# Kernel optimization log

Measured on AMD Instinct MI355X. Metric: run time of the kernel, lower is better.

Reference implementation:

```python
"""Hybrid bidirectional encoder trunk (Hymba-style parallel head groups).

Each layer: RMSNorm -> one combined input projection whose columns are split
between a multi-head latent attention group (low-rank q / kv compression plus a
decoupled shared rotary key, DeepSeek-V3 style) and a grouped-query attention
group (per-head RMS-normalised q/k, 2-D axial rotary over a GRID_W-wide token
grid, Flux / Qwen-Image style). Both groups attend bidirectionally over all
positions, swept in 128-query blocks. Each group output is RMS-normalised, the
two are concatenated and sent through one output projection, then added to the
residual. A squared-ReLU MLP follows (pre-RMSNorm, residual add). 16 learned
meta tokens are prepended before layer 0 and dropped after the final RMSNorm.

Inputs:  x_prompt (BATCH, SEQ, D_MODEL), x_sample (DEC_BATCH, DEC_SEQ, D_MODEL)
Outputs: (y_prompt (BATCH, SEQ, D_MODEL), y_sample (DEC_BATCH, DEC_SEQ, D_MODEL))
"""
import jax, jax.numpy as jnp
from jax import lax
import numpy as np

D_MODEL = 1024
BATCH = 2
SEQ = 16384
DEPTH = 2
DEC_BATCH = 4
DEC_SEQ = 8192

N_META = 16
GRID_W = 64
Q_BLOCK = 128
ROPE_THETA = 10000.0
NORM_EPS = 1e-6

MLA_HEADS = 8
MLA_Q_LORA = 384
MLA_KV_LORA = 256
MLA_NOPE = 64
MLA_ROPE = 32
MLA_V = 64
MLA_QK = MLA_NOPE + MLA_ROPE
MLA_OUT = MLA_HEADS * MLA_V

GQA_HEADS = 8
GQA_KV_HEADS = 2
GQA_GROUP = GQA_HEADS // GQA_KV_HEADS
GQA_HEAD_DIM = 64
GQA_AXIS_DIM = GQA_HEAD_DIM // 2
GQA_OUT = GQA_HEADS * GQA_HEAD_DIM

MIX_WIDTH = MLA_OUT + GQA_OUT
D_FF = 4 * D_MODEL

IN_SIZES = (MLA_Q_LORA, MLA_KV_LORA, MLA_ROPE,
            GQA_HEADS * GQA_HEAD_DIM, GQA_KV_HEADS * GQA_HEAD_DIM, GQA_KV_HEADS * GQA_HEAD_DIM)
IN_COLS = sum(IN_SIZES)
IN_OFFSETS = tuple(int(v) for v in np.cumsum(IN_SIZES)[:-1])


def rms_norm(x, g):
    xf = x.astype(jnp.float32)
    y = xf * lax.rsqrt(jnp.mean(xf * xf, axis=-1, keepdims=True) + NORM_EPS)
    return (y * g.astype(jnp.float32)).astype(x.dtype)


def inv_freq(dim):
    return 1.0 / (ROPE_THETA ** (jnp.arange(0, dim, 2, dtype=jnp.float32) / dim))


def cos_sin(ang):
    a = jnp.concatenate([ang, ang], axis=-1)
    return jnp.cos(a), jnp.sin(a)


def apply_rope(x, cos, sin):
    half = x.shape[-1] // 2
    x1, x2 = x[..., :half], x[..., half:]
    rot = jnp.concatenate([-x2, x1], axis=-1)
    c = cos[None, :, None, :].astype(x.dtype)
    s = sin[None, :, None, :].astype(x.dtype)
    return x * c + rot * s


def apply_axial_rope(x, row_cs, col_cs):
    xr = apply_rope(x[..., :GQA_AXIS_DIM], *row_cs)
    xc = apply_rope(x[..., GQA_AXIS_DIM:], *col_cs)
    return jnp.concatenate([xr, xc], axis=-1)


def block_attention(q, k, v, scale):
    """Bidirectional softmax attention over all keys, 128-query blocks.
    q: (B, L, Hk, G, D); k: (B, L, Hk, D); v: (B, L, Hk, Dv) -> (B, L, Hk, G, Dv).
    The N_META leading meta queries form their own leading block."""
    B, L, Hk, G, D = q.shape
    n = L - N_META
    nb = n // Q_BLOCK

    def attend(qb):
        s = jnp.einsum('bqhgd,bkhd->bhgqk', qb, k).astype(jnp.float32) * scale
        p = jax.nn.softmax(s, axis=-1).astype(v.dtype)
        return jnp.einsum('bhgqk,bkhe->bqhge', p, v)

    o_meta = attend(q[:, :N_META])
    qr = q[:, N_META:].reshape(B, nb, Q_BLOCK, Hk, G, D)
    qr = jnp.moveaxis(qr, 1, 0)
    o_real = lax.map(attend, qr)
    o_real = jnp.moveaxis(o_real, 0, 1).reshape(B, n, Hk, G, v.shape[-1])
    return jnp.concatenate([o_meta, o_real], axis=1)


def encoder_layer(x, mla_cs, row_cs, col_cs, attn_norm_g, w_in, q_a_norm_g, w_q_b,
                  kv_a_norm_g, w_kv_b, gqa_q_norm_g, gqa_k_norm_g, mla_out_norm_g,
                  gqa_out_norm_g, w_out, mlp_norm_g, w_up, w_down):
    B, L, _ = x.shape
    h = rms_norm(x, attn_norm_g)
    proj = h @ w_in
    c_q, c_kv, k_rope, gq, gk, gv = jnp.split(proj, IN_OFFSETS, axis=-1)

    q = (rms_norm(c_q, q_a_norm_g) @ w_q_b).reshape(B, L, MLA_HEADS, MLA_QK)
    q_pe = apply_rope(q[..., MLA_NOPE:], *mla_cs)
    q_mla = jnp.concatenate([q[..., :MLA_NOPE], q_pe], axis=-1)[:, :, :, None, :]
    kv = (rms_norm(c_kv, kv_a_norm_g) @ w_kv_b).reshape(B, L, MLA_HEADS, MLA_NOPE + MLA_V)
    k_nope, v_mla = kv[..., :MLA_NOPE], kv[..., MLA_NOPE:]
    k_pe = apply_rope(k_rope[:, :, None, :], *mla_cs)
    k_mla = jnp.concatenate(
        [k_nope, jnp.broadcast_to(k_pe, (B, L, MLA_HEADS, MLA_ROPE))], axis=-1)
    o_mla = block_attention(q_mla, k_mla, v_mla, MLA_QK ** -0.5).reshape(B, L, MLA_OUT)

    gq = rms_norm(gq.reshape(B, L, GQA_HEADS, GQA_HEAD_DIM), gqa_q_norm_g)
    gk = rms_norm(gk.reshape(B, L, GQA_KV_HEADS, GQA_HEAD_DIM), gqa_k_norm_g)
    gv = gv.reshape(B, L, GQA_KV_HEADS, GQA_HEAD_DIM)
    gq = apply_axial_rope(gq, row_cs, col_cs).reshape(B, L, GQA_KV_HEADS, GQA_GROUP, GQA_HEAD_DIM)
    gk = apply_axial_rope(gk, row_cs, col_cs)
    o_gqa = block_attention(gq, gk, gv, GQA_HEAD_DIM ** -0.5).reshape(B, L, GQA_OUT)

    mixed = jnp.concatenate([rms_norm(o_mla, mla_out_norm_g),
                             rms_norm(o_gqa, gqa_out_norm_g)], axis=-1) @ w_out
    x = x + mixed

    u = rms_norm(x, mlp_norm_g) @ w_up
    return x + jnp.square(jax.nn.relu(u)) @ w_down


def run_trunk(x, meta_tokens, attn_norm_g, w_in, q_a_norm_g, w_q_b, kv_a_norm_g, w_kv_b,
              gqa_q_norm_g, gqa_k_norm_g, mla_out_norm_g, gqa_out_norm_g, w_out,
              mlp_norm_g, w_up, w_down, final_norm_g):
    B, n, _ = x.shape
    L = n + N_META
    meta = jnp.broadcast_to(meta_tokens.astype(x.dtype)[None], (B, N_META, D_MODEL))
    h = jnp.concatenate([meta, x], axis=1)

    pos = jnp.arange(L, dtype=jnp.float32)
    mla_cs = cos_sin(pos[:, None] * inv_freq(MLA_ROPE)[None, :])

    rows_n = n // GRID_W
    t_rows = jnp.repeat(jnp.arange(rows_n, dtype=jnp.float32), GRID_W)
    t_cols = jnp.tile(jnp.arange(GRID_W, dtype=jnp.float32), rows_n)
    zeros = jnp.zeros((N_META,), jnp.float32)
    f_ax = inv_freq(GQA_AXIS_DIM)
    row_cs = cos_sin(jnp.concatenate([zeros, t_rows])[:, None] * f_ax[None, :])
    col_cs = cos_sin(jnp.concatenate([zeros, t_cols])[:, None] * f_ax[None, :])

    for l in range(DEPTH):
        h = encoder_layer(h, mla_cs, row_cs, col_cs, attn_norm_g[l], w_in[l], q_a_norm_g[l],
                          w_q_b[l], kv_a_norm_g[l], w_kv_b[l], gqa_q_norm_g[l],
                          gqa_k_norm_g[l], mla_out_norm_g[l], gqa_out_norm_g[l], w_out[l],
                          mlp_norm_g[l], w_up[l], w_down[l])
    h = rms_norm(h, final_norm_g)
    return h[:, N_META:]


def setup_inputs(seed: int = 0) -> dict:
    key = jax.random.key(seed)
    ks = jax.random.split(key, 20)
    f32 = jnp.float32

    def w(k, shape, fan_in):
        return jax.random.normal(k, shape, f32) * (fan_in ** -0.5)

    def gain(k, shape):
        return 1.0 + 0.1 * jax.random.normal(k, shape, f32)

    return {
        "x_prompt": jax.random.normal(ks[0], (BATCH, SEQ, D_MODEL), f32),
        "x_sample": jax.random.normal(ks[1], (DEC_BATCH, DEC_SEQ, D_MODEL), f32),
        "meta_tokens": jax.random.normal(ks[2], (N_META, D_MODEL), f32),
        "attn_norm_g": gain(ks[3], (DEPTH, D_MODEL)),
        "w_in": w(ks[4], (DEPTH, D_MODEL, IN_COLS), D_MODEL),
        "q_a_norm_g": gain(ks[5], (DEPTH, MLA_Q_LORA)),
        "w_q_b": w(ks[6], (DEPTH, MLA_Q_LORA, MLA_HEADS * MLA_QK), MLA_Q_LORA),
        "kv_a_norm_g": gain(ks[7], (DEPTH, MLA_KV_LORA)),
        "w_kv_b": w(ks[8], (DEPTH, MLA_KV_LORA, MLA_HEADS * (MLA_NOPE + MLA_V)), MLA_KV_LORA),
        "gqa_q_norm_g": gain(ks[9], (DEPTH, GQA_HEAD_DIM)),
        "gqa_k_norm_g": gain(ks[10], (DEPTH, GQA_HEAD_DIM)),
        "mla_out_norm_g": gain(ks[11], (DEPTH, MLA_OUT)),
        "gqa_out_norm_g": gain(ks[12], (DEPTH, GQA_OUT)),
        "w_out": w(ks[13], (DEPTH, MIX_WIDTH, D_MODEL), MIX_WIDTH),
        "mlp_norm_g": gain(ks[14], (DEPTH, D_MODEL)),
        "w_up": w(ks[15], (DEPTH, D_MODEL, D_FF), D_MODEL),
        "w_down": w(ks[16], (DEPTH, D_FF, D_MODEL), D_FF),
        "final_norm_g": gain(ks[17], (D_MODEL,)),
    }


def reference(x_prompt, x_sample, meta_tokens, attn_norm_g, w_in, q_a_norm_g, w_q_b,
              kv_a_norm_g, w_kv_b, gqa_q_norm_g, gqa_k_norm_g, mla_out_norm_g,
              gqa_out_norm_g, w_out, mlp_norm_g, w_up, w_down, final_norm_g):
    y_prompt = run_trunk(x_prompt, meta_tokens, attn_norm_g, w_in, q_a_norm_g, w_q_b,
                         kv_a_norm_g, w_kv_b, gqa_q_norm_g, gqa_k_norm_g, mla_out_norm_g,
                         gqa_out_norm_g, w_out, mlp_norm_g, w_up, w_down, final_norm_g)
    y_sample = run_trunk(x_sample, meta_tokens, attn_norm_g, w_in, q_a_norm_g, w_q_b,
                         kv_a_norm_g, w_kv_b, gqa_q_norm_g, gqa_k_norm_g, mla_out_norm_g,
                         gqa_out_norm_g, w_out, mlp_norm_g, w_up, w_down, final_norm_g)
    return (y_prompt, y_sample)
```

## Files before the change

### kernel.hip

```cpp
#include <hip/hip_runtime.h>
#include <hip/hip_cooperative_groups.h>
#include <stdint.h>
#include <cstdio>
namespace cg = cooperative_groups;

#ifndef PROBE_MASK
#define PROBE_MASK 0
#endif
#ifndef MK_MULTI
#define MK_MULTI 0
#endif

typedef unsigned short u16;
typedef short bf16x8 __attribute__((ext_vector_type(8)));
typedef float f32x16 __attribute__((ext_vector_type(16)));
typedef unsigned u32x4 __attribute__((ext_vector_type(4)));
typedef unsigned u32x2 __attribute__((ext_vector_type(2)));
typedef float f32x2v __attribute__((ext_vector_type(2)));
typedef __bf16 bf16x2v __attribute__((ext_vector_type(2)));
#define DI __device__ __forceinline__
#define WAVE_LDS_FENCE() asm volatile("s_waitcnt lgkmcnt(0)" ::: "memory")
#define MFMA(a, b, c) __builtin_amdgcn_mfma_f32_32x32x16_bf16((a), (b), (c), 0, 0, 0)

constexpr int MPAD = 66304;
constexpr int NTM = 518;
constexpr float EPS = 1e-6f;
constexpr float LOG2E = 1.4426950408889634f;
constexpr float QSCALE_M = 0.10206207261596575f * LOG2E;
constexpr float QSCALE_G = 0.125f * LOG2E;

constexpr size_t SZ_WIN = 1536ull * 1024, SZ_WQB = 768ull * 384, SZ_WKVB = 1024ull * 256, SZ_WOUT = 1024ull * 1024,
                 SZ_WUP = 4096ull * 1024, SZ_WDN = 1024ull * 4096;
constexpr size_t WO_IN = 0, WO_QB = WO_IN + SZ_WIN, WO_KVB = WO_QB + SZ_WQB, WO_OUT = WO_KVB + SZ_WKVB, WO_UP = WO_OUT + SZ_WOUT,
                 WO_DN = WO_UP + SZ_WUP, W_LAYER = WO_DN + SZ_WDN;
constexpr size_t OFF_W = 0;
constexpr size_t OFF_TAB = OFF_W + 2 * W_LAYER * 2;
constexpr size_t OFF_XMETA = OFF_TAB + 16400ull * 16 * 8;
constexpr size_t OFF_SSQ = OFF_XMETA + 96ull * 1024 * 4;
constexpr size_t OFF_CNT = OFF_SSQ + 4ull * MPAD * 4;
constexpr size_t OFF_HN = OFF_CNT + 1024;
constexpr size_t OFF_CQ = OFF_HN + (size_t)MPAD * 1024 * 2;
constexpr size_t OFF_CKV = OFF_CQ + (size_t)MPAD * 384 * 2;
constexpr size_t OFF_KN = OFF_CKV + (size_t)MPAD * 256 * 2;
constexpr size_t OFF_KPE = OFF_KN + (size_t)MPAD * 512 * 2;
constexpr size_t OFF_VMT = OFF_KPE + (size_t)MPAD * 32 * 2;
constexpr size_t OFF_QG = OFF_VMT + (size_t)MPAD * 512 * 2;
constexpr size_t OFF_KG = OFF_QG + (size_t)MPAD * 512 * 2;
constexpr size_t OFF_VGT = OFF_KG + (size_t)MPAD * 128 * 2;
constexpr size_t OFF_END = OFF_VGT + (size_t)MPAD * 128 * 2;
constexpr size_t OFF_U = OFF_CQ;
static_assert(OFF_U + (size_t)259 * 128 * 4096 * 2 <= OFF_END, "U fits");
static_assert(OFF_END <= 536870912ull, "workspace");

struct Params {
  const float* xp; const float* xs; const float* meta;
  const float* attn_g; const float* w_in; const float* qa_g; const float* w_qb; const float* kva_g; const float* w_kvb;
  const float* gq_g; const float* gk_g; const float* mo_g; const float* go_g; const float* w_out; const float* mlp_g;
  const float* w_up; const float* w_dn; const float* fin_g;
  float* out; char* ws;
  int phase_lo, phase_hi, probe, pad_;
};

DI unsigned pack2(float a, float b) { f32x2v f = {a, b}; bf16x2v v = __builtin_convertvector(f, bf16x2v); return __builtin_bit_cast(unsigned, v); }
DI u16 f2bf(float a) { return (u16)(pack2(a, 0.f) & 0xffffu); }
DI void store4(u16* dst, float a, float b, float c, float d) { u32x2 v = {pack2(a, b), pack2(c, d)}; *(u32x2*)dst = v; }
DI int crow(int i, int h) { return (i & 3) + 8 * (i >> 2) + 4 * h; }
DI int swap23(int r) { return (r & 0x13) | ((r & 4) << 1) | ((r & 8) >> 1); }
DI float xhalf(float v) { return __shfl_xor(v, 32); }

DI void decode_tile(int T, int& seq, int& i) {
  if (T < 258) { seq = (T >= 129) ? 1 : 0; i = T - seq * 129; }
  else { int u = T - 258; int q = u / 65; seq = 2 + q; i = u - q * 65; }
}
DI int seq_base(int seq) { return seq < 2 ? seq * 16512 : 33024 + (seq - 2) * 8320; }

DI const float* xrow_src(const Params& p, int g, bool from_input) {
  int T = g >> 7, r = g & 127, seq, i; decode_tile(T, seq, i);
  if (i == 0) {
    if (r < 112) return nullptr;
    return from_input ? p.meta + (size_t)(r - 112) * 1024 : (const float*)(p.ws + OFF_XMETA) + (size_t)(seq * 16 + r - 112) * 1024;
  }
  int j = (i - 1) * 128 + r;
  if (seq < 2) { size_t row = (size_t)seq * 16384 + j; return from_input ? p.xp + row * 1024 : p.out + row * 1024; }
  size_t row = (size_t)(seq - 2) * 8192 + j;
  return from_input ? p.xs + row * 1024 : p.out + (32768 + row) * 1024;
}
DI float* xrow_dst(const Params& p, int g) {
  int T = g >> 7, r = g & 127, seq, i; decode_tile(T, seq, i);
  if (i == 0) {
    if (r < 112) return nullptr;
    return (float*)(p.ws + OFF_XMETA) + (size_t)(seq * 16 + r - 112) * 1024;
  }
  int j = (i - 1) * 128 + r;
  if (seq < 2) { size_t row = (size_t)seq * 16384 + j; return p.out + row * 1024; }
  size_t row = (size_t)(seq - 2) * 8192 + j;
  return p.out + (32768 + row) * 1024;
}

DI int mapcol(int kind, int n) {
  if (kind == 1) { if (n < 640) return n; if (n < 1408) return n + 32; if (n < 1440) return 640 + (n - 1408); return -1; }
  if (kind == 2) { if (n < 512) return (n >> 6) * 96 + (n & 63); int m = n - 512; return (m >> 5) * 96 + 64 + (m & 31); }
  if (kind == 3) { if (n < 512) return (n >> 6) * 128 + (n & 63); int m = n - 512; return (m >> 6) * 128 + 64 + (m & 63); }
  return n;
}
DI void prep_weight(const float* __restrict__ src, int Nsrc, u16* __restrict__ dst, int Nout, int K, const float* gA, const float* gB,
                    int ksplit, int kind, int gtid, int gthreads) {
  const int total = Nout * (K >> 3);
  for (int u = gtid; u < total; u += gthreads) {
    const int n = u % Nout, kc = u / Nout;
    const int col = mapcol(kind, n);
    const int k = kc * 8;
    float v[8];
#pragma unroll
    for (int j = 0; j < 8; ++j) {
      float x = 0.f;
      if (col >= 0) {
        x = src[(size_t)(k + j) * Nsrc + col];
        if (gA) x *= (k + j < ksplit) ? gA[k + j] : gB[k + j - ksplit];
      }
      v[j] = x;
    }
    u32x4 o = {pack2(v[0], v[1]), pack2(v[2], v[3]), pack2(v[4], v[5]), pack2(v[6], v[7])};
    *(u32x4*)(dst + (size_t)n * K + k) = o;
  }
}

DI void phase_prep(const Params& p, int tid) {
  const int gtid = blockIdx.x * 256 + tid, gthreads = gridDim.x * 256;
  u16* W = (u16*)(p.ws + OFF_W);
  for (int l = 0; l < 2; ++l) {
    u16* Wl = W + (size_t)l * W_LAYER;
    prep_weight(p.w_in + (size_t)l * 1024 * 1440, 1440, Wl + WO_IN, 1536, 1024, nullptr, nullptr, 0, 1, gtid, gthreads);
    prep_weight(p.w_qb + (size_t)l * 384 * 768, 768, Wl + WO_QB, 768, 384, p.qa_g + l * 384, p.qa_g + l * 384, 384, 2, gtid, gthreads);
    prep_weight(p.w_kvb + (size_t)l * 256 * 1024, 1024, Wl + WO_KVB, 1024, 256, p.kva_g + l * 256, p.kva_g + l * 256, 256, 3, gtid, gthreads);
    prep_weight(p.w_out + (size_t)l * 1024 * 1024, 1024, Wl + WO_OUT, 1024, 1024, p.mo_g + l * 512, p.go_g + l * 512, 512, 0, gtid, gthreads);
    prep_weight(p.w_up + (size_t)l * 1024 * 4096, 4096, Wl + WO_UP, 4096, 1024, nullptr, nullptr, 0, 0, gtid, gthreads);
    prep_weight(p.w_dn + (size_t)l * 4096 * 1024, 1024, Wl + WO_DN, 1024, 4096, nullptr, nullptr, 0, 0, gtid, gthreads);
  }
  float2* tab = (float2*)(p.ws + OFF_TAB);
  for (int u = gtid; u < 16400 * 16; u += gthreads) {
    const int pos = u >> 4, f = u & 15;
    const float invf = 1.0f / powf(10000.0f, (float)(2 * f) / 32.0f);
    const float ang = (float)pos * invf;
    const double rev = (double)ang * 0.15915494309189535;
    const double fr = rev - rint(rev);
    const float x = (float)(2.0 * fr);
    tab[u] = make_float2(cospif(x), sinpif(x));
  }
  float* xm = (float*)(p.ws + OFF_XMETA);
  for (int u = gtid; u < 96 * 1024; u += gthreads) xm[u] = p.meta[u & 16383];
  int* cnt = (int*)(p.ws + OFF_CNT);
  if (gtid < 64) cnt[gtid] = 0;
}

DI void phase_norm(const Params& p, const float* __restrict__ gain, bool from_input, bool zero_ssq, int tid) {
  const int lane = tid & 63;
  const int gw = blockIdx.x * 4 + (tid >> 6), nw = gridDim.x * 4;
  u16* HN = (u16*)(p.ws + OFF_HN);
  float* ssq = (float*)(p.ws + OFF_SSQ);
  for (int g = gw; g < MPAD; g += nw) {
    const float* xr = xrow_src(p, g, from_input);
    u16* hr = HN + (size_t)g * 1024;
    if (!xr) {
      u32x4 z = {0u, 0u, 0u, 0u};
      *(u32x4*)(hr + lane * 16) = z;
      *(u32x4*)(hr + lane * 16 + 8) = z;
    } else {
      float4 v[4];
#pragma unroll
      for (int q = 0; q < 4; ++q) v[q] = ((const float4*)xr)[lane + 64 * q];
      float ss = 0.f;
#pragma unroll
      for (int q = 0; q < 4; ++q) ss += v[q].x * v[q].x + v[q].y * v[q].y + v[q].z * v[q].z + v[q].w * v[q].w;
#pragma unroll
      for (int o = 32; o >= 1; o >>= 1) ss += __shfl_xor(ss, o);
      const float rstd = rsqrtf(ss * (1.0f / 1024.0f) + EPS);
#pragma unroll
      for (int q = 0; q < 4; ++q) {
        const float4 gg = ((const float4*)gain)[lane + 64 * q];
        store4(hr + 4 * (lane + 64 * q), v[q].x * rstd * gg.x, v[q].y * rstd * gg.y, v[q].z * rstd * gg.z, v[q].w * rstd * gg.w);
      }
    }
    if (zero_ssq && lane < 4) ssq[(size_t)lane * MPAD + g] = 0.f;
  }
}

DI void phase_final(const Params& p, int tid) {
  const int lane = tid & 63;
  const int gw = blockIdx.x * 4 + (tid >> 6), nw = gridDim.x * 4;
  for (int g = gw; g < MPAD; g += nw) {
    if (((g >> 7) == 0) || ((g >> 7) == 129) || ((g >> 7) >= 258 && ((g >> 7) - 258) % 65 == 0)) continue;
    float* xr = xrow_dst(p, g);
    float4 v[4];
#pragma unroll
    for (int q = 0; q < 4; ++q) v[q] = ((const float4*)xr)[lane + 64 * q];
    float ss = 0.f;
#pragma unroll
    for (int q = 0; q < 4; ++q) ss += v[q].x * v[q].x + v[q].y * v[q].y + v[q].z * v[q].z + v[q].w * v[q].w;
#pragma unroll
    for (int o = 32; o >= 1; o >>= 1) ss += __shfl_xor(ss, o);
    const float rstd = rsqrtf(ss * (1.0f / 1024.0f) + EPS);
#pragma unroll
    for (int q = 0; q < 4; ++q) {
      const float4 gg = ((const float4*)p.fin_g)[lane + 64 * q];
      float4 o = make_float4(v[q].x * rstd * gg.x, v[q].y * rstd * gg.y, v[q].z * rstd * gg.z, v[q].w * rstd * gg.w);
      ((float4*)xr)[lane + 64 * q] = o;
    }
  }
}

constexpr int GP = 72;
struct APLin { const u16* A; int lda; DI const u16* ptr(int row, int k0) const { return A + (size_t)row * lda + k0; } };
struct APMix { const u16* QM; const u16* QG;
  DI const u16* ptr(int row, int k0) const { return k0 < 512 ? QM + (size_t)row * 768 + (k0 >> 6) * 96 : QG + (size_t)row * 512 + (k0 - 512); } };

template <bool MIDK, class AP, class EPI>
DI void gemm_tile(const AP& ap, const u16* __restrict__ W, int ldw, int K, int m0, int n0, const EPI& epi, char* smem, float r0, float r1, int tid, bool dry) {
  constexpr int SBUF = 2 * 128 * GP;
  u16* sA = (u16*)smem;
  u16* sB = sA + 128 * GP;
  const int lane = tid & 63, wave = tid >> 6, r = lane & 31, h = lane >> 5, wm = wave >> 1, wn = wave & 1;
  const int lrow = tid >> 3, lkc = (tid & 7) * 8;
  u32x4 ra[4], rb[4];
  f32x16 acc[2][2];
#pragma unroll
  for (int a = 0; a < 2; ++a)
#pragma unroll
    for (int b = 0; b < 2; ++b)
#pragma unroll
      for (int i = 0; i < 16; ++i) acc[a][b][i] = 0.f;
  const int nk = K >> 6;
#pragma unroll
  for (int q = 0; q < 4; ++q) {
    ra[q] = *(const u32x4*)(ap.ptr(m0 + lrow + 32 * q, 0) + lkc);
    rb[q] = *(const u32x4*)(W + (size_t)(n0 + lrow + 32 * q) * ldw + lkc);
  }
  __syncthreads();
#pragma unroll
  for (int q = 0; q < 4; ++q) {
    *(u32x4*)(sA + (lrow + 32 * q) * GP + lkc) = ra[q];
    *(u32x4*)(sB + (lrow + 32 * q) * GP + lkc) = rb[q];
  }
  if (nk > 1) {
#pragma unroll
    for (int q = 0; q < 4; ++q) {
      ra[q] = *(const u32x4*)(ap.ptr(m0 + lrow + 32 * q, 64) + lkc);
      rb[q] = *(const u32x4*)(W + (size_t)(n0 + lrow + 32 * q) * ldw + 64 + lkc);
    }
  }
  __syncthreads();
  for (int kt = 0; kt < nk; ++kt) {
    const int cb = (kt & 1) * SBUF, nb_ = SBUF - cb;
    if (kt + 1 < nk) {
#pragma unroll
      for (int q = 0; q < 4; ++q) {
        *(u32x4*)(sA + nb_ + (lrow + 32 * q) * GP + lkc) = ra[q];
        *(u32x4*)(sB + nb_ + (lrow + 32 * q) * GP + lkc) = rb[q];
      }
      if (kt + 2 < nk) {
        const int k0 = (kt + 2) << 6;
#pragma unroll
        for (int q = 0; q < 4; ++q) {
          ra[q] = *(const u32x4*)(ap.ptr(m0 + lrow + 32 * q, k0) + lkc);
          rb[q] = *(const u32x4*)(W + (size_t)(n0 + lrow + 32 * q) * ldw + k0 + lkc);
        }
      }
    }
#pragma unroll
    for (int ks = 0; ks < 4; ++ks) {
      bf16x8 wf[2], xf[2];
#pragma unroll
      for (int a = 0; a < 2; ++a) {
        wf[a] = *(const bf16x8*)(sB + cb + (wn * 64 + a * 32 + r) * GP + ks * 16 + h * 8);
        xf[a] = *(const bf16x8*)(sA + cb + (wm * 64 + a * 32 + r) * GP + ks * 16 + h * 8);
      }
#pragma unroll
      for (int a = 0; a < 2; ++a)
#pragma unroll
        for (int b = 0; b < 2; ++b) acc[a][b] = MFMA(wf[a], xf[b], acc[a][b]);
    }
    if (MIDK && kt == 7) {
#pragma unroll
      for (int a = 0; a < 2; ++a)
#pragma unroll
        for (int i = 0; i < 16; ++i) { acc[a][0][i] *= r0; acc[a][1][i] *= r1; }
    }
    __syncthreads();
  }
  if (!dry) epi(acc, n0 + wn * 64, m0 + wm * 64, lane, (u16*)smem + wave * 64 * GP);
}

struct ColId { DI int operator()(int ch) const { return ch * 8; } };
struct ColRope { DI int operator()(int ch) const { return (ch >> 2) * 96 + (ch & 3) * 8; } };

template <class COLF>
DI void stage_store(f32x16 (&acc)[2][2], u16* wl, int lane, u16* dst0, size_t pitch, const COLF& colf) {
  const int r = lane & 31, h = lane >> 5;
#pragma unroll
  for (int rb = 0; rb < 2; ++rb)
#pragma unroll
    for (int lb = 0; lb < 2; ++lb)
#pragma unroll
      for (int g4 = 0; g4 < 4; ++g4)
        store4(wl + (lb * 32 + r) * GP + rb * 32 + 8 * g4 + 4 * h, acc[rb][lb][4 * g4], acc[rb][lb][4 * g4 + 1], acc[rb][lb][4 * g4 + 2], acc[rb][lb][4 * g4 + 3]);
  WAVE_LDS_FENCE();
#pragma unroll
  for (int it = 0; it < 8; ++it) {
    const int row = it * 8 + (lane >> 3), ch = lane & 7;
    const u32x4 v = *(const u32x4*)(wl + row * GP + ch * 8);
    *(u32x4*)(dst0 + (size_t)row * pitch + colf(ch)) = v;
  }
  WAVE_LDS_FENCE();
}

DI void rope16(float (&v)[16], const float2* __restrict__ tabrow, int h) {
#pragma unroll
  for (int i = 0; i < 8; ++i) {
    const int f = (i & 3) + 8 * (i >> 2) + 4 * h;
    const float2 cs = tabrow[f];
    const float x1 = v[i], x2 = v[i + 8];
    v[i] = x1 * cs.x - x2 * cs.y;
    v[i + 8] = x2 * cs.x + x1 * cs.y;
  }
}

struct EpiIn {
  u16 *CQ, *CKV, *QG, *KG, *VGT, *KPE; float *ssq_q, *ssq_kv; const float *gq_g, *gk_g; const float2* tab;
  DI void operator()(f32x16 (&acc)[2][2], int nb, int mb, int lane, u16* wl) const {
    const int r = lane & 31, h = lane >> 5;
    int seq, it; decode_tile(mb >> 7, seq, it);
#pragma unroll
    for (int ti = 0; ti < 2; ++ti) {
      const int g = mb + ti * 32 + r, rr = g & 127;
      if (nb < 640) {
        float ss = 0.f;
#pragma unroll
        for (int fi = 0; fi < 2; ++fi)
#pragma unroll
          for (int i = 0; i < 16; ++i) ss += acc[fi][ti][i] * acc[fi][ti][i];
        ss += xhalf(ss);
        if (h == 0) unsafeAtomicAdd((nb < 384 ? ssq_q : ssq_kv) + g, ss);
      } else if (nb < 1280) {
        const bool isq = nb < 1152;
        const float* gg = isq ? gq_g : gk_g;
        float ss = 0.f;
#pragma unroll
        for (int fi = 0; fi < 2; ++fi)
#pragma unroll
          for (int i = 0; i < 16; ++i) ss += acc[fi][ti][i] * acc[fi][ti][i];
        ss += xhalf(ss);
        const float rstd = rsqrtf(ss * (1.0f / 64.0f) + EPS);
        const float osc = isq ? QSCALE_G : 1.0f;
        int prow = 0, pcol = 0;
        if (it > 0) { const int j = (it - 1) * 128 + rr; prow = j >> 6; pcol = j & 63; }
        u16* dst = isq ? QG + (size_t)g * 512 + (nb - 640) : KG + (size_t)g * 128 + (nb - 1152);
#pragma unroll
        for (int fi = 0; fi < 2; ++fi) {
          const int pos = fi == 0 ? prow : pcol;
          float v[16];
#pragma unroll
          for (int i = 0; i < 16; ++i) v[i] = acc[fi][ti][i] * rstd * gg[fi * 32 + crow(i, h)];
          rope16(v, tab + pos * 16, h);
#pragma unroll
          for (int g4 = 0; g4 < 4; ++g4)
            store4(dst + fi * 32 + 8 * g4 + 4 * h, v[4 * g4] * osc, v[4 * g4 + 1] * osc, v[4 * g4 + 2] * osc, v[4 * g4 + 3] * osc);
        }
      } else if (nb < 1408) {
#pragma unroll
        for (int fi = 0; fi < 2; ++fi)
#pragma unroll
          for (int i = 0; i < 16; ++i) VGT[(size_t)(nb - 1280 + fi * 32 + crow(i, h)) * MPAD + g] = f2bf(acc[fi][ti][i]);
      } else if (nb == 1408) {
        int pos = 128 * it + rr - 112; pos = pos < 0 ? 0 : pos;
        float v[16];
#pragma unroll
        for (int i = 0; i < 16; ++i) v[i] = acc[0][ti][i];
        rope16(v, tab + pos * 16, h);
#pragma unroll
        for (int g4 = 0; g4 < 4; ++g4) store4(KPE + (size_t)g * 32 + 8 * g4 + 4 * h, v[4 * g4], v[4 * g4 + 1], v[4 * g4 + 2], v[4 * g4 + 3]);
      }
    }
    if (nb < 384) stage_store(acc, wl, lane, CQ + (size_t)mb * 384 + nb, 384, ColId());
    else if (nb < 640) stage_store(acc, wl, lane, CKV + (size_t)mb * 256 + (nb - 384), 256, ColId());
  }
};

struct EpiQB {
  u16* QM; const float* ssq_q; const float2* tab;
  DI void operator()(f32x16 (&acc)[2][2], int nb, int mb, int lane, u16* wl) const {
    const int r = lane & 31, h = lane >> 5;
    int seq, it; decode_tile(mb >> 7, seq, it);
#pragma unroll
    for (int ti = 0; ti < 2; ++ti) {
      const int g = mb + ti * 32 + r, rr = g & 127;
      const float sc = rsqrtf(ssq_q[g] * (1.0f / 384.0f) + EPS) * QSCALE_M;
      if (nb < 512) {
#pragma unroll
        for (int fi = 0; fi < 2; ++fi)
#pragma unroll
          for (int i = 0; i < 16; ++i) acc[fi][ti][i] *= sc;
      } else {
        int pos = 128 * it + rr - 112; pos = pos < 0 ? 0 : pos;
#pragma unroll
        for (int fi = 0; fi < 2; ++fi) {
          float v[16];
#pragma unroll
          for (int i = 0; i < 16; ++i) v[i] = acc[fi][ti][i] * sc;
          rope16(v, tab + pos * 16, h);
#pragma unroll
          for (int i = 0; i < 16; ++i) acc[fi][ti][i] = v[i];
        }
      }
    }
    if (nb < 512) stage_store(acc, wl, lane, QM + (size_t)mb * 768 + (nb >> 6) * 96, 768, ColId());
    else stage_store(acc, wl, lane, QM + (size_t)mb * 768 + ((nb - 512) >> 5) * 96 + 64, 768, ColRope());
  }
};

struct EpiKVB {
  u16 *KN, *VMT; const float* ssq_kv;
  DI void operator()(f32x16 (&acc)[2][2], int nb, int mb, int lane, u16* wl) const {
    const int r = lane & 31, h = lane >> 5;
#pragma unroll
    for (int ti = 0; ti < 2; ++ti) {
      const int g = mb + ti * 32 + r;
      const float sc = rsqrtf(ssq_kv[g] * (1.0f / 256.0f) + EPS);
      if (nb < 512) {
#pragma unroll
        for (int fi = 0; fi < 2; ++fi)
#pragma unroll
          for (int i = 0; i < 16; ++i) acc[fi][ti][i] *= sc;
      } else {
#pragma unroll
        for (int fi = 0; fi < 2; ++fi)
#pragma unroll
          for (int i = 0; i < 16; ++i) VMT[(size_t)(nb - 512 + fi * 32 + crow(i, h)) * MPAD + g] = f2bf(acc[fi][ti][i] * sc);
      }
    }
    if (nb < 512) stage_store(acc, wl, lane, KN + (size_t)mb * 512 + nb, 512, ColId());
  }
};

DI void res_bases(const Params& p, int mt, bool from_input, const float*& sb, float*& db, int& minrow) {
  int seq, it; decode_tile(mt, seq, it);
  float* xm = (float*)(p.ws + OFF_XMETA);
  if (it == 0) {
    minrow = 112;
    db = xm + ((ptrdiff_t)seq * 16 - 112) * 1024;
    sb = from_input ? p.meta - 112 * 1024 : db;
  } else {
    minrow = 0;
    const size_t row = seq < 2 ? (size_t)seq * 16384 + (size_t)(it - 1) * 128 : 32768 + (size_t)(seq - 2) * 8192 + (size_t)(it - 1) * 128;
    db = p.out + row * 1024;
    sb = from_input ? (seq < 2 ? p.xp + row * 1024 : p.xs + (row - 32768) * 1024) : db;
  }
}

struct EpiRes {
  const float* sb; float* db; int minrow; float fin0, fin1;
  DI void operator()(f32x16 (&acc)[2][2], int nb, int mb, int lane, u16* wl) const {
    const int r = lane & 31, h = lane >> 5, mbl = mb & 127;
    float* wf = (float*)wl;
#pragma unroll
    for (int fi = 0; fi < 2; ++fi) {
#pragma unroll
      for (int ti = 0; ti < 2; ++ti) {
        const float sc = ti == 0 ? fin0 : fin1;
#pragma unroll
        for (int g4 = 0; g4 < 4; ++g4) {
          float4 o = make_float4(acc[fi][ti][4 * g4] * sc, acc[fi][ti][4 * g4 + 1] * sc, acc[fi][ti][4 * g4 + 2] * sc, acc[fi][ti][4 * g4 + 3] * sc);
          *(float4*)(wf + (ti * 32 + r) * 36 + 8 * g4 + 4 * h) = o;
        }
      }
      WAVE_LDS_FENCE();
#pragma unroll
      for (int it = 0; it < 8; ++it) {
        const int row = it * 8 + (lane >> 3), ch = lane & 7;
        const float4 a = *(const float4*)(wf + row * 36 + ch * 4);
        const int trow = mbl + row;
        if (trow >= minrow) {
          const size_t off = (size_t)trow * 1024 + nb + fi * 32 + ch * 4;
          float4 x = *(const float4*)(sb + off);
          x.x += a.x; x.y += a.y; x.z += a.z; x.w += a.w;
          *(float4*)(db + off) = x;
        }
      }
      WAVE_LDS_FENCE();
    }
  }
};

struct EpiUp {
  u16* U0;
  DI void operator()(f32x16 (&acc)[2][2], int nb, int mb, int lane, u16* wl) const {
#pragma unroll
    for (int ti = 0; ti < 2; ++ti)
#pragma unroll
      for (int fi = 0; fi < 2; ++fi)
#pragma unroll
        for (int i = 0; i < 16; ++i) { const float a = fmaxf(acc[fi][ti][i], 0.f); acc[fi][ti][i] = a * a; }
    stage_store(acc, wl, lane, U0 + (size_t)mb * 4096 + nb, 4096, ColId());
  }
};

constexpr float ATT_THR = 8.0f;

template <int DQK>
struct AttnCtx {
  static constexpr int KP = DQK + 8, NKS = DQK / 16, KCH = DQK / 8, NKL = 64 * KCH / 256, KBUF = 64 * KP, VBUF = 64 * GP;
  const u16 *Kb, *KPEb, *Vt; int kpitch, rowk0, nt, tid, r, h, sr;
  u16 *sK, *sV;
  bf16x8 qf[NKS], kone, qm;
  f32x16 o[2];
  float mref, l;
  u32x4 rk[NKL], rv[2];

  int koff[NKL], voff[2];
  DI void init_offs() {
#pragma unroll
    for (int q = 0; q < NKL; ++q) {
      const int c = tid + 256 * q, row = c / KCH, cc = c % KCH;
      koff[q] = (DQK == 96 && cc >= 8) ? row * 32 + (cc - 8) * 8 : row * kpitch + cc * 8;
    }
#pragma unroll
    for (int q = 0; q < 2; ++q) { const int c = tid + 256 * q, dv = c >> 3, kc = c & 7; voff[q] = dv * MPAD + kc * 8; }
  }
  DI void gload_k(int t) {
    const int row0 = rowk0 + t * 64;
    const u16* kt = Kb + (size_t)row0 * kpitch;
    const u16* pt = KPEb + (size_t)row0 * 32;
#pragma unroll
    for (int q = 0; q < NKL; ++q) {
      const int c = tid + 256 * q, cc = c % KCH;
      rk[q] = *(const u32x4*)(((DQK == 96 && cc >= 8) ? pt : kt) + koff[q]);
    }
  }
  DI void gload_v(int t) {
    const u16* vt = Vt + (rowk0 + t * 64);
#pragma unroll
    for (int q = 0; q < 2; ++q) rv[q] = *(const u32x4*)(vt + voff[q]);
  }
  DI void sstore_k(int buf) {
#pragma unroll
    for (int q = 0; q < NKL; ++q) {
      const int c = tid + 256 * q, row = c / KCH, cc = c % KCH;
      *(u32x4*)(sK + buf * KBUF + row * KP + cc * 8) = rk[q];
    }
  }
  DI void sstore_v(int buf) {
#pragma unroll
    for (int q = 0; q < 2; ++q) {
      const int c = tid + 256 * q, dv = c >> 3, kc = c & 7;
      *(u32x4*)(sV + buf * VBUF + dv * GP + kc * 8) = rv[q];
    }
  }
  DI void qk(int buf, f32x16 (&s)[2]) {
    const u16* kb = sK + buf * KBUF + sr * KP + h * 8;
#pragma unroll
    for (int kb2 = 0; kb2 < 2; ++kb2)
#pragma unroll
      for (int i = 0; i < 16; ++i) s[kb2][i] = 0.f;
#pragma unroll
    for (int ks = 0; ks < NKS; ++ks)
#pragma unroll
      for (int kb2 = 0; kb2 < 2; ++kb2) {
        const bf16x8 a = *(const bf16x8*)(kb + kb2 * 32 * KP + ks * 16);
        s[kb2] = MFMA(a, qf[ks], s[kb2]);
      }
    s[0] = MFMA(kone, qm, s[0]);
    s[1] = MFMA(kone, qm, s[1]);
  }
  template <int PAR>
  DI void step(int t, f32x16 (&cur)[2], f32x16 (&nxt)[2]) {
    if (t + 1 < nt) sstore_k(PAR ^ 1);
    if (t > 0) sstore_v(PAR);
    __syncthreads();
    if (t + 1 < nt) qk(PAR ^ 1, nxt);
    float mx = fmaxf(cur[0][0], cur[1][0]);
#pragma unroll
    for (int i = 1; i < 16; ++i) mx = fmaxf(fmaxf(cur[0][i], cur[1][i]), mx);
    if (__builtin_amdgcn_ballot_w64(mx > ATT_THR) != 0ull) {
      asm volatile("" ::: "memory");
      mx = fmaxf(mx, xhalf(mx));
      const float want = mref + fmaxf(mx, 0.f);
      const float mn = __uint_as_float(pack2(want, 0.f) << 16);
      const float d = mn - mref;
      const float alpha = __builtin_amdgcn_exp2f(-d);
      mref = mn;
      l *= alpha;
#pragma unroll
      for (int a = 0; a < 2; ++a)
#pragma unroll
        for (int i = 0; i < 16; ++i) { o[a][i] *= alpha; cur[a][i] -= d; nxt[a][i] -= d; }
      u32x4 q4 = {h == 0 ? (pack2(-mn, 0.f) & 0xffffu) : 0u, 0u, 0u, 0u};
      qm = __builtin_bit_cast(bf16x8, q4);
    }
    float psum = 0.f;
#pragma unroll
    for (int kb2 = 0; kb2 < 2; ++kb2)
#pragma unroll
      for (int i = 0; i < 16; ++i) { const float pv = __builtin_amdgcn_exp2f(cur[kb2][i]); cur[kb2][i] = pv; psum += pv; }
    l += psum;
    if (t + 2 < nt) gload_k(t + 2);
    if (t + 1 < nt) gload_v(t + 1);
    const u16* vb = sV + PAR * VBUF + r * GP + h * 8;
#pragma unroll
    for (int kb2 = 0; kb2 < 2; ++kb2)
#pragma unroll
      for (int s2 = 0; s2 < 2; ++s2) {
        u32x4 pk = {pack2(cur[kb2][8 * s2], cur[kb2][8 * s2 + 1]), pack2(cur[kb2][8 * s2 + 2], cur[kb2][8 * s2 + 3]),
                    pack2(cur[kb2][8 * s2 + 4], cur[kb2][8 * s2 + 5]), pack2(cur[kb2][8 * s2 + 6], cur[kb2][8 * s2 + 7])};
        const bf16x8 pf = __builtin_bit_cast(bf16x8, pk);
#pragma unroll
        for (int db = 0; db < 2; ++db) {
          const bf16x8 a = *(const bf16x8*)(vb + db * 32 * GP + kb2 * 32 + s2 * 16);
          o[db] = MFMA(a, pf, o[db]);
        }
      }
  }
};

template <int DQK>
DI void attn_item(const u16* __restrict__ Qb, int qpitch, const u16* __restrict__ Kb, int kpitch, const u16* __restrict__ KPEb,
                  const u16* __restrict__ Vt, float* __restrict__ ssq, int rowq0, int rowk0, int nt, char* smem, int tid, bool dry) {
  typedef AttnCtx<DQK> C;
  C c;
  const int lane = tid & 63, wave = tid >> 6, r = lane & 31, h = lane >> 5;
  c.Kb = Kb; c.KPEb = KPEb; c.Vt = Vt; c.kpitch = kpitch; c.rowk0 = rowk0; c.nt = nt; c.tid = tid; c.r = r; c.h = h; c.sr = swap23(r);
  c.sK = (u16*)smem; c.sV = c.sK + 2 * C::KBUF;
  c.init_offs();
  const int myrow = rowq0 + wave * 32 + r;
  {
    const u16* qrow = Qb + (size_t)myrow * qpitch + h * 8;
#pragma unroll
    for (int ks = 0; ks < C::NKS; ++ks) c.qf[ks] = *(const bf16x8*)(qrow + ks * 16);
  }
#pragma unroll
  for (int a = 0; a < 2; ++a)
#pragma unroll
    for (int i = 0; i < 16; ++i) c.o[a][i] = 0.f;
  c.mref = 0.f; c.l = 0.f;
  {
    u32x4 k1 = {h == 0 ? 0x3F80u : 0u, 0u, 0u, 0u}, z4 = {0u, 0u, 0u, 0u};
    c.kone = __builtin_bit_cast(bf16x8, k1); c.qm = __builtin_bit_cast(bf16x8, z4);
  }
  f32x16 sa[2], sb[2];
  c.gload_k(0); c.gload_v(0);
  __syncthreads();
  c.sstore_k(0); c.sstore_v(0);
  if (nt > 1) c.gload_k(1);
  __syncthreads();
  c.qk(0, sa);
#pragma unroll
  for (int i = 0; i < 16; ++i) {
    sa[0][i] = -1e30f;
    if (swap23(crow(i, h)) < 16) sa[1][i] = -1e30f;
  }
  int t = 0;
  for (; t + 1 < nt; t += 2) {
    c.template step<0>(t, sa, sb);
    c.template step<1>(t + 1, sb, sa);
  }
  if (t < nt) c.template step<0>(t, sa, sb);
  if (dry) return;
  float l = c.l;
  l += xhalf(l);
  const float inv = 1.0f / l;
  float ss = 0.f;
  u16* orow = (u16*)Qb + (size_t)myrow * qpitch;
#pragma unroll
  for (int db = 0; db < 2; ++db)
#pragma unroll
    for (int g4 = 0; g4 < 4; ++g4) {
      const float a0 = c.o[db][4 * g4] * inv, a1 = c.o[db][4 * g4 + 1] * inv, a2 = c.o[db][4 * g4 + 2] * inv, a3 = c.o[db][4 * g4 + 3] * inv;
      ss += a0 * a0 + a1 * a1 + a2 * a2 + a3 * a3;
      store4(orow + db * 32 + 8 * g4 + 4 * h, a0, a1, a2, a3);
    }
  ss += xhalf(ss);
  if (h == 0) unsafeAtomicAdd(ssq + myrow, ss);
}

constexpr int N_ITEMS = 8288;
DI void phase_attn(const Params& p, int layer, char* smem, int* s_item, int tid, bool dry) {
  int* cnt = (int*)(p.ws + OFF_CNT) + layer + (dry ? 2 : 0);
  u16* QM = (u16*)(p.ws + OFF_HN);
  const u16* KN = (const u16*)(p.ws + OFF_KN);
  const u16* KPE = (const u16*)(p.ws + OFF_KPE);
  const u16* VMT = (const u16*)(p.ws + OFF_VMT);
  u16* QG = (u16*)(p.ws + OFF_QG);
  const u16* KG = (const u16*)(p.ws + OFF_KG);
  const u16* VGT = (const u16*)(p.ws + OFF_VGT);
  float* ssq = (float*)(p.ws + OFF_SSQ);
  for (;;) {
    if (tid == 0) *s_item = atomicAdd(cnt, 1);
    __syncthreads();
    const int it = *s_item;
    __syncthreads();
    if (it >= N_ITEMS) break;
    int grp, seq, head, qi, nt;
    if (it < 4128) { grp = it / 2064; const int u = it - grp * 2064; const int sh = u / 129; qi = u - sh * 129; seq = sh >> 3; head = sh & 7; nt = 257; }
    else { const int u0 = it - 4128; grp = u0 / 2080; const int u = u0 - grp * 2080; const int sh = u / 65; qi = u - sh * 65; seq = 2 + (sh >> 3); head = sh & 7; nt = 129; }
    const int P = seq_base(seq);
    if (grp == 0)
      attn_item<96>(QM + head * 96, 768, KN + head * 64, 512, KPE, VMT + (size_t)head * 64 * MPAD, ssq + 2 * (size_t)MPAD, P + qi * 128, P + 64, nt, smem, tid, dry);
    else
      attn_item<64>(QG + head * 64, 512, KG + (head >> 2) * 64, 128, nullptr, VGT + (size_t)(head >> 2) * 64 * MPAD, ssq + 3 * (size_t)MPAD, P + qi * 128, P + 64, nt, smem, tid, dry);
  }
}

__global__ void __launch_bounds__(256, 2) mega(Params pin) {
  __shared__ __attribute__((aligned(16))) char smem[2 * 2 * 128 * GP * 2];
  __shared__ int s_item;
  const int G = gridDim.x, b = blockIdx.x;
  const int vb = ((G & 7) == 0) ? ((b & 7) * (G >> 3) + (b >> 3)) : b;
  for (int st = pin.phase_lo; st < pin.phase_hi; ++st) {
    int ph; bool dry = false;
    if (st == 0) ph = 0;
    else if (st == 41) ph = 21;
    else {
      const int u = st - 1, lay = u / 20, v = u - lay * 20, sb = v >> 1;
      dry = (v & 1) == 0;
      if (dry && !((pin.probe >> sb) & 1)) continue;
      ph = 1 + lay * 10 + sb;
    }
    if (st > pin.phase_lo) cg::this_grid().sync();
    Params p = pin;
    asm volatile("" : "+s"(p.xp), "+s"(p.xs), "+s"(p.meta), "+s"(p.attn_g), "+s"(p.w_in), "+s"(p.qa_g), "+s"(p.w_qb), "+s"(p.kva_g), "+s"(p.w_kvb), "+s"(p.gq_g));
    asm volatile("" : "+s"(p.gk_g), "+s"(p.mo_g), "+s"(p.go_g), "+s"(p.w_out), "+s"(p.mlp_g), "+s"(p.w_up), "+s"(p.w_dn), "+s"(p.fin_g), "+s"(p.out), "+s"(p.ws));
    int tid = threadIdx.x;
    asm volatile("" : "+v"(tid));
    const int lane = tid & 63, wave = tid >> 6, r = lane & 31;
    float* ssq = (float*)(p.ws + OFF_SSQ);
    const float2* tab = (const float2*)(p.ws + OFF_TAB);
    if (ph == 0) { phase_prep(p, tid); continue; }
    if (ph == 21) { phase_final(p, tid); continue; }
    const int layer = (ph - 1) / 10, sub = (ph - 1) % 10;
    const u16* Wl = (const u16*)(p.ws + OFF_W) + (size_t)layer * W_LAYER;
    if (sub == 0) {
      phase_norm(p, p.attn_g + layer * 1024, layer == 0, true, tid);
    } else if (sub == 1) {
      EpiIn e; e.CQ = (u16*)(p.ws + OFF_CQ); e.CKV = (u16*)(p.ws + OFF_CKV); e.QG = (u16*)(p.ws + OFF_QG); e.KG = (u16*)(p.ws + OFF_KG);
      e.VGT = (u16*)(p.ws + OFF_VGT); e.KPE = (u16*)(p.ws + OFF_KPE); e.ssq_q = ssq; e.ssq_kv = ssq + MPAD;
      e.gq_g = p.gq_g + layer * 64; e.gk_g = p.gk_g + layer * 64; e.tab = tab;
      APLin ap{(const u16*)(p.ws + OFF_HN), 1024};
      for (int t = vb; t < NTM * 12; t += G) { const int mt = t / 12, nt = t - mt * 12; gemm_tile<false>(ap, Wl + WO_IN, 1024, 1024, mt * 128, nt * 128, e, smem, 1.f, 1.f, tid, dry); }
    } else if (sub == 2) {
      EpiQB e2; e2.QM = (u16*)(p.ws + OFF_HN); e2.ssq_q = ssq; e2.tab = tab;
      EpiKVB e3; e3.KN = (u16*)(p.ws + OFF_KN); e3.VMT = (u16*)(p.ws + OFF_VMT); e3.ssq_kv = ssq + MPAD;
      APLin a2{(const u16*)(p.ws + OFF_CQ), 384};
      APLin a3{(const u16*)(p.ws + OFF_CKV), 256};
      for (int t = vb; t < NTM * 14; t += G) {
        if (t < NTM * 6) { const int mt = t / 6, nt = t - mt * 6; gemm_tile<false>(a2, Wl + WO_QB, 384, 384, mt * 128, nt * 128, e2, smem, 1.f, 1.f, tid, dry); }
        else { const int u = t - NTM * 6; const int mt = u >> 3, nt = u & 7; gemm_tile<false>(a3, Wl + WO_KVB, 256, 256, mt * 128, nt * 128, e3, smem, 1.f, 1.f, tid, dry); }
      }
    } else if (sub == 3) {
      phase_attn(p, layer, smem, &s_item, tid, dry);
    } else if (sub == 4) {
      APMix ap{(const u16*)(p.ws + OFF_HN), (const u16*)(p.ws + OFF_QG)};
      for (int t = vb; t < NTM * 8; t += G) {
        const int mt = t >> 3, nt = t & 7;
        const int g0 = mt * 128 + (wave >> 1) * 64 + r;
        const float ra0 = rsqrtf(ssq[2 * (size_t)MPAD + g0] * (1.0f / 512.0f) + EPS), rg0 = rsqrtf(ssq[3 * (size_t)MPAD + g0] * (1.0f / 512.0f) + EPS);
        const float ra1 = rsqrtf(ssq[2 * (size_t)MPAD + g0 + 32] * (1.0f / 512.0f) + EPS), rg1 = rsqrtf(ssq[3 * (size_t)MPAD + g0 + 32] * (1.0f / 512.0f) + EPS);
        EpiRes e; res_bases(p, mt, layer == 0, e.sb, e.db, e.minrow); e.fin0 = rg0; e.fin1 = rg1;
        gemm_tile<true>(ap, Wl + WO_OUT, 1024, 1024, mt * 128, nt * 128, e, smem, ra0 / rg0, ra1 / rg1, tid, dry);
      }
    } else if (sub == 5) {
      phase_norm(p, p.mlp_g + layer * 1024, false, false, tid);
    } else if (sub == 6 || sub == 8) {
      const int mh = (sub - 6) >> 1;
      EpiUp e; e.U0 = (u16*)(p.ws + OFF_U) - (size_t)mh * 259 * 128 * 4096;
      APLin ap{(const u16*)(p.ws + OFF_HN), 1024};
      for (int t = vb; t < 259 * 32; t += G) {
        int ml, nt;
        if (t < 256 * 32) { const int blk = t >> 6, w = t & 63; ml = (blk >> 2) * 8 + (w >> 3); nt = (blk & 3) * 8 + (w & 7); }
        else { ml = t >> 5; nt = t & 31; }
        gemm_tile<false>(ap, Wl + WO_UP, 1024, 1024, (mh * 259 + ml) * 128, nt * 128, e, smem, 1.f, 1.f, tid, dry);
      }
    } else {
      const int mh = (sub - 7) >> 1;
      APLin ap{(const u16*)(p.ws + OFF_U) - (size_t)mh * 259 * 128 * 4096, 4096};
      for (int t = vb; t < 259 * 8; t += G) {
        const int mt = mh * 259 + (t >> 3), nt = t & 7;
        EpiRes e; res_bases(p, mt, false, e.sb, e.db, e.minrow); e.fin0 = 1.f; e.fin1 = 1.f;
        gemm_tile<false>(ap, Wl + WO_DN, 4096, 4096, mt * 128, nt * 128, e, smem, 1.f, 1.f, tid, dry);
      }
    }
  }
}

extern "C" void kernel_launch(void* const* d_in, const int* in_sizes, int n_in, void* d_out, int out_size, void* d_ws, size_t ws_size,
                              hipStream_t stream) {
  static int grid_blocks = 0;
  if (!grid_blocks) {
    int dev = 0, cus = 0, per_cu = 0;
    hipGetDevice(&dev);
    hipDeviceGetAttribute(&cus, hipDeviceAttributeMultiprocessorCount, dev);
    hipOccupancyMaxActiveBlocksPerMultiprocessor(&per_cu, mega, 256, 0);
    if (per_cu > 2) per_cu = 2;
    if (per_cu < 1) per_cu = 1;
    grid_blocks = cus * per_cu;
  }
  Params p{};
  p.xp = (const float*)d_in[0]; p.xs = (const float*)d_in[1]; p.meta = (const float*)d_in[2];
  p.attn_g = (const float*)d_in[3]; p.w_in = (const float*)d_in[4]; p.qa_g = (const float*)d_in[5]; p.w_qb = (const float*)d_in[6];
  p.kva_g = (const float*)d_in[7]; p.w_kvb = (const float*)d_in[8]; p.gq_g = (const float*)d_in[9]; p.gk_g = (const float*)d_in[10];
  p.mo_g = (const float*)d_in[11]; p.go_g = (const float*)d_in[12]; p.w_out = (const float*)d_in[13]; p.mlp_g = (const float*)d_in[14];
  p.w_up = (const float*)d_in[15]; p.w_dn = (const float*)d_in[16]; p.fin_g = (const float*)d_in[17];
  p.out = (float*)d_out; p.ws = (char*)d_ws;
#if MK_MULTI
  for (int ph = 0; ph < 42; ++ph) {
    p.phase_lo = ph; p.phase_hi = ph + 1; p.probe = PROBE_MASK;
    if (ph > 0 && ph < 41 && ((ph - 1) & 1) == 0 && !((PROBE_MASK >> (((ph - 1) % 20) >> 1)) & 1)) continue;
    hipLaunchKernelGGL(mega, dim3(grid_blocks), dim3(256), 0, stream, p);
  }
#else
  p.phase_lo = 0; p.phase_hi = 42; p.probe = PROBE_MASK;
  void* args[] = {&p};
  hipError_t e = hipLaunchCooperativeKernel((void*)mega, dim3(grid_blocks), dim3(256), args, 0, stream);
  if (e != hipSuccess) fprintf(stderr, "cooperative launch failed: %s (grid %d)\n", hipGetErrorString(e), grid_blocks);
#endif
}
```

Baseline: 16.13 ms.

## Software-pipeline GEMM mainloop with two register stages and interleaved loads

Rewrites the shared GEMM tile mainloop to hold two k-tiles of global loads in registers and unroll the k loop by two. Each per-ks MFMA step is interleaved with one quarter of the LDS stores and global prefetches, and prefetch depth grows to three tiles ahead. The goal is to hide global-load and LDS-store latency behind MFMA work and to drop one barrier per pair of k-tiles. In exchange it roughly doubles the staging registers, which may lower occupancy, and it assumes the number of k-tiles is even.

```diff
diff --git a/kernel.hip b/kernel.hip
--- a/kernel.hip
+++ b/kernel.hip
@@ -221,7 +221,7 @@
   u16* sB = sA + 128 * GP;
   const int lane = tid & 63, wave = tid >> 6, r = lane & 31, h = lane >> 5, wm = wave >> 1, wn = wave & 1;
   const int lrow = tid >> 3, lkc = (tid & 7) * 8;
-  u32x4 ra[4], rb[4];
+  u32x4 ra0[4], rb0[4], ra1[4], rb1[4];
   f32x16 acc[2][2];
 #pragma unroll
   for (int a = 0; a < 2; ++a)
@@ -230,63 +230,46 @@
 #pragma unroll
       for (int i = 0; i < 16; ++i) acc[a][b][i] = 0.f;
   const int nk = K >> 6;
-#pragma unroll
-  for (int q = 0; q < 4; ++q) {
-    ra[q] = *(const u32x4*)(ap.ptr(m0 + lrow + 32 * q, 0) + lkc);
-    rb[q] = *(const u32x4*)(W + (size_t)(n0 + lrow + 32 * q) * ldw + lkc);
-  }
+#define GLOADQ(RA, RB, KT, q) do { const int k0_ = (KT) << 6; \
+    RA[q] = *(const u32x4*)(ap.ptr(m0 + lrow + 32 * (q), k0_) + lkc); RB[q] = *(const u32x4*)(W + (size_t)(n0 + lrow + 32 * (q)) * ldw + k0_ + lkc); } while (0)
+#define GLOAD(RA, RB, KT) do { GLOADQ(RA, RB, KT, 0); GLOADQ(RA, RB, KT, 1); GLOADQ(RA, RB, KT, 2); GLOADQ(RA, RB, KT, 3); } while (0)
+#define SSTOREQ(RA, RB, ST, q) do { \
+    *(u32x4*)(sA + (ST) * SBUF + (lrow + 32 * (q)) * GP + lkc) = RA[q]; *(u32x4*)(sB + (ST) * SBUF + (lrow + 32 * (q)) * GP + lkc) = RB[q]; } while (0)
+#define SSTORE(RA, RB, ST) do { SSTOREQ(RA, RB, ST, 0); SSTOREQ(RA, RB, ST, 1); SSTOREQ(RA, RB, ST, 2); SSTOREQ(RA, RB, ST, 3); } while (0)
+#define COMPUTE1(ST, ks) do { bf16x8 wf[2], xf[2]; \
+    _Pragma("unroll") for (int a = 0; a < 2; ++a) { wf[a] = *(const bf16x8*)(sB + (ST) * SBUF + (wn * 64 + a * 32 + r) * GP + (ks) * 16 + h * 8); \
+                                                   xf[a] = *(const bf16x8*)(sA + (ST) * SBUF + (wm * 64 + a * 32 + r) * GP + (ks) * 16 + h * 8); } \
+    _Pragma("unroll") for (int a = 0; a < 2; ++a) _Pragma("unroll") for (int b = 0; b < 2; ++b) acc[a][b] = MFMA(wf[a], xf[b], acc[a][b]); } while (0)
+  GLOAD(ra0, rb0, 0);
+  GLOAD(ra1, rb1, 1);
   __syncthreads();
-#pragma unroll
-  for (int q = 0; q < 4; ++q) {
-    *(u32x4*)(sA + (lrow + 32 * q) * GP + lkc) = ra[q];
-    *(u32x4*)(sB + (lrow + 32 * q) * GP + lkc) = rb[q];
-  }
-  if (nk > 1) {
-#pragma unroll
-    for (int q = 0; q < 4; ++q) {
-      ra[q] = *(const u32x4*)(ap.ptr(m0 + lrow + 32 * q, 64) + lkc);
-      rb[q] = *(const u32x4*)(W + (size_t)(n0 + lrow + 32 * q) * ldw + 64 + lkc);
-    }
-  }
+  SSTORE(ra0, rb0, 0);
+  if (nk > 2) GLOAD(ra0, rb0, 2);
   __syncthreads();
-  for (int kt = 0; kt < nk; ++kt) {
-    const int cb = (kt & 1) * SBUF, nb_ = SBUF - cb;
-    if (kt + 1 < nk) {
-#pragma unroll
-      for (int q = 0; q < 4; ++q) {
-        *(u32x4*)(sA + nb_ + (lrow + 32 * q) * GP + lkc) = ra[q];
-        *(u32x4*)(sB + nb_ + (lrow + 32 * q) * GP + lkc) = rb[q];
-      }
-      if (kt + 2 < nk) {
-        const int k0 = (kt + 2) << 6;
-#pragma unroll
-        for (int q = 0; q < 4; ++q) {
-          ra[q] = *(const u32x4*)(ap.ptr(m0 + lrow + 32 * q, k0) + lkc);
-          rb[q] = *(const u32x4*)(W + (size_t)(n0 + lrow + 32 * q) * ldw + k0 + lkc);
-        }
-      }
-    }
-#pragma unroll
-    for (int ks = 0; ks < 4; ++ks) {
-      bf16x8 wf[2], xf[2];
-#pragma unroll
-      for (int a = 0; a < 2; ++a) {
-        wf[a] = *(const bf16x8*)(sB + cb + (wn * 64 + a * 32 + r) * GP + ks * 16 + h * 8);
-        xf[a] = *(const bf16x8*)(sA + cb + (wm * 64 + a * 32 + r) * GP + ks * 16 + h * 8);
-      }
+  for (int kt = 0; kt < nk; kt += 2) {
+    const bool l3 = kt + 3 < nk, s2 = kt + 2 < nk, l4 = kt + 4 < nk;
+    COMPUTE1(0, 0); SSTOREQ(ra1, rb1, 1, 0); if (l3) GLOADQ(ra1, rb1, kt + 3, 0);
+    COMPUTE1(0, 1); SSTOREQ(ra1, rb1, 1, 1); if (l3) GLOADQ(ra1, rb1, kt + 3, 1);
+    COMPUTE1(0, 2); SSTOREQ(ra1, rb1, 1, 2); if (l3) GLOADQ(ra1, rb1, kt + 3, 2);
+    COMPUTE1(0, 3); SSTOREQ(ra1, rb1, 1, 3); if (l3) GLOADQ(ra1, rb1, kt + 3, 3);
+    __syncthreads();
+    COMPUTE1(1, 0); if (s2) SSTOREQ(ra0, rb0, 0, 0); if (l4) GLOADQ(ra0, rb0, kt + 4, 0);
+    COMPUTE1(1, 1); if (s2) SSTOREQ(ra0, rb0, 0, 1); if (l4) GLOADQ(ra0, rb0, kt + 4, 1);
+    COMPUTE1(1, 2); if (s2) SSTOREQ(ra0, rb0, 0, 2); if (l4) GLOADQ(ra0, rb0, kt + 4, 2);
+    COMPUTE1(1, 3); if (s2) SSTOREQ(ra0, rb0, 0, 3); if (l4) GLOADQ(ra0, rb0, kt + 4, 3);
+    if (MIDK && kt == 6) {
 #pragma unroll
       for (int a = 0; a < 2; ++a)
 #pragma unroll
-        for (int b = 0; b < 2; ++b) acc[a][b] = MFMA(wf[a], xf[b], acc[a][b]);
-    }
-    if (MIDK && kt == 7) {
-#pragma unroll
-      for (int a = 0; a < 2; ++a)
-#pragma unroll
         for (int i = 0; i < 16; ++i) { acc[a][0][i] *= r0; acc[a][1][i] *= r1; }
     }
     __syncthreads();
   }
+#undef GLOADQ
+#undef SSTOREQ
+#undef COMPUTE1
+#undef GLOAD
+#undef SSTORE
   if (!dry) epi(acc, n0 + wn * 64, m0 + wm * 64, lane, (u16*)smem + wave * 64 * GP);
 }
 
```

Result: faster. 15.69 ms (-2.7%).
